# Kernel tuning notes

Hardware: AMD Instinct MI355X
Metric: run time of the kernel (lower is better)

Reference implementation:

```python
"""Two layers of a hybrid streaming encoder with parallel head groups (Hymba-style), run for two request groups with the same weights.

Each layer: h = h + W_out( concat[ mixer_A(xn), mixer_B(xn) ] ), where xn = RMSNorm(h) and one combined input projection W_in feeds both mixers.
  mixer A (short gated convolution, 1024 channels): y_A = B * conv3_causal(C * X) * silu(Z_A)
  mixer B (gated DeltaNet, 8 heads x 128): causal conv4 + SiLU on q/k/v, L2-normalised q/k, beta = sigmoid(.),
    per-head decay g = -exp(A_log) * softplus(a + dt_bias); S_t = exp(g_t) (I - beta_t k_t k_t^T) S_{t-1} + beta_t k_t v_t^T,
    o_t = S_t^T q_t (exact chunked WY form), then RMSNorm(o) * w * silu(Z_B).
16 learned meta tokens are prepended to each new stream (group i) and dropped from the output; final RMSNorm.

Inputs:
  x_prompt       (BATCH, SEQ, D_MODEL)          first frames of new streams (positions 0..SEQ-1)
  x_sample       (DEC_BATCH, DEC_SEQ, D_MODEL)  next frames of running streams (positions PAST_LEN..)
  state_conv_a   (DEPTH, DEC_BATCH, 2, 1024)    last 2 conv-input rows (C*X) of mixer A
  state_conv_qkv (DEPTH, DEC_BATCH, 3, 3072)    last 3 pre-conv q|k|v rows of mixer B
  state_delta    (DEPTH, DEC_BATCH, 8, 128, 128) gated-delta state S (key dim x value dim)
  weights: meta_tokens (16, D), norm_w (DEPTH, D), w_in (DEPTH, D, 8208), conv_a_w (DEPTH, 3, 1024),
    conv_qkv_w (DEPTH, 4, 3072), a_log (DEPTH, 8), dt_bias (DEPTH, 8), o_norm_w (DEPTH, 128),
    w_out (DEPTH, 2048, D), final_norm_w (D,)
Output tuple:
  (y_prompt (BATCH, SEQ, D_MODEL), y_sample (DEC_BATCH, DEC_SEQ, D_MODEL),
   prompt_conv_a (DEPTH, BATCH, 2, 1024), prompt_conv_qkv (DEPTH, BATCH, 3, 3072), prompt_delta (DEPTH, BATCH, 8, 128, 128),
   sample_conv_a (DEPTH, DEC_BATCH, 2, 1024), sample_conv_qkv (DEPTH, DEC_BATCH, 3, 3072), sample_delta (DEPTH, DEC_BATCH, 8, 128, 128))
"""
import math
import jax, jax.numpy as jnp
from jax import lax
import numpy as np

D_MODEL = 2048
BATCH = 4
SEQ = 8192
DEPTH = 2
DEC_BATCH = 8
DEC_SEQ = 64

CHUNK = 64
N_META = 16
D_CONV_BR = 1024
CONV_A_W = 3
N_HEADS = 8
HEAD_DIM = 128
D_DELTA = N_HEADS * HEAD_DIM
D_QKV = 3 * D_DELTA
CONV_QKV_W = 4
D_MIX = D_CONV_BR + D_DELTA
PROJ_SIZES = (D_CONV_BR, D_CONV_BR, D_CONV_BR, D_CONV_BR, D_QKV, D_DELTA, N_HEADS, N_HEADS)
D_PROJ = sum(PROJ_SIZES)
PROJ_CUTS = [int(c) for c in np.cumsum(PROJ_SIZES)[:-1]]
EPS = 1e-6


def _rmsnorm(x, w):
    xf = x.astype(jnp.float32)
    y = xf * lax.rsqrt(jnp.mean(xf * xf, axis=-1, keepdims=True) + EPS) * w.astype(jnp.float32)
    return y.astype(x.dtype)


def _l2norm(x):
    return x * lax.rsqrt(jnp.sum(x * x, axis=-1, keepdims=True) + EPS)


def _causal_conv(u_full, w):
    width = w.shape[0]
    l = u_full.shape[1] - width + 1
    out = u_full[:, 0:l] * w[0]
    for j in range(1, width):
        out = out + u_full[:, j:j + l] * w[j]
    return out


def _gdn_chunked(q, k, v, g, beta, s0, chunk):
    """Exact gated delta rule in chunked WY form.
    q, k: (B, L, H, DK) (q pre-scaled), v: (B, L, H, DV), g, beta: (B, L, H), s0: (B, H, DK, DV); L % chunk == 0.
    Returns final state (B, H, DK, DV) and outputs (B, L, H, DV)."""
    b, l, h, _ = q.shape
    n = l // chunk

    def blk(t):
        t = t.reshape((b, n, chunk, h) + t.shape[3:])
        return jnp.moveaxis(t, (1, 3), (0, 2))

    qc, kc, vc, bc = blk(q), blk(k), blk(v), blk(beta)
    gc = jnp.cumsum(blk(g), axis=-1)
    idx = jnp.arange(chunk)
    causal = idx[:, None] >= idx[None, :]
    strict = idx[:, None] > idx[None, :]
    decay = jnp.exp(jnp.where(causal, gc[..., :, None] - gc[..., None, :], -jnp.inf))
    kk = jnp.einsum('nbhid,nbhjd->nbhij', kc * bc[..., None], kc) * decay
    eye = jnp.eye(chunk, dtype=kk.dtype)
    a_mat = jnp.where(strict, kk, 0.0) + eye
    t_mat = lax.linalg.triangular_solve(a_mat, jnp.broadcast_to(eye, a_mat.shape),
                                        left_side=True, lower=True, unit_diagonal=True)
    u = jnp.einsum('nbhij,nbhjd->nbhid', t_mat, vc * bc[..., None])
    w = jnp.einsum('nbhij,nbhjd->nbhid', t_mat, kc * (bc * jnp.exp(gc))[..., None])
    qk = jnp.einsum('nbhid,nbhjd->nbhij', qc, kc) * decay

    def step(s, inp):
        q_i, k_i, u_i, w_i, g_i, qk_i = inp
        v_new = u_i - jnp.einsum('bhcd,bhde->bhce', w_i, s)
        o = (jnp.einsum('bhcd,bhde->bhce', q_i * jnp.exp(g_i)[..., None], s)
             + jnp.einsum('bhij,bhje->bhie', qk_i, v_new))
        g_last = g_i[..., -1]
        s = (s * jnp.exp(g_last)[..., None, None]
             + jnp.einsum('bhcd,bhce->bhde', k_i * jnp.exp(g_last[..., None] - g_i)[..., None], v_new))
        return s, o

    s_fin, o = lax.scan(step, s0, (qc, kc, u, w, gc, qk))
    o = jnp.moveaxis(o, (0, 2), (1, 3)).reshape(b, l, h, v.shape[-1])
    return s_fin, o


def _layer(h, conv_a_prev, conv_qkv_prev, s_prev, n_meta,
           norm_w, w_in, conv_a_w, conv_qkv_w, a_log, dt_bias, o_norm_w, w_out):
    dt = h.dtype
    f32 = jnp.float32
    b, l, _ = h.shape
    xn = _rmsnorm(h, norm_w)
    proj = jnp.einsum('bld,dp->blp', xn, w_in)
    a_b, a_c, a_x, a_z, qkv, z_b, b_logit, a_logit = jnp.split(proj, PROJ_CUTS, axis=-1)

    u_full = jnp.concatenate([conv_a_prev.astype(dt), a_c * a_x], axis=1)
    y_a = a_b * _causal_conv(u_full, conv_a_w) * jax.nn.silu(a_z)
    new_conv_a = u_full[:, -(CONV_A_W - 1):]

    qkv_full = jnp.concatenate([conv_qkv_prev.astype(dt), qkv], axis=1)
    new_conv_qkv = qkv_full[:, -(CONV_QKV_W - 1):]
    qkv_c = jax.nn.silu(_causal_conv(qkv_full, conv_qkv_w)).astype(f32)
    q, k, v = jnp.split(qkv_c, 3, axis=-1)
    q = _l2norm(q.reshape(b, l, N_HEADS, HEAD_DIM)) * (HEAD_DIM ** -0.5)
    k = _l2norm(k.reshape(b, l, N_HEADS, HEAD_DIM))
    v = v.reshape(b, l, N_HEADS, HEAD_DIM)
    beta = jax.nn.sigmoid(b_logit.astype(f32))
    g = -jnp.exp(a_log.astype(f32)) * jax.nn.softplus(a_logit.astype(f32) + dt_bias.astype(f32))
    s = s_prev.astype(f32)
    if n_meta > 0:
        s, o_meta = _gdn_chunked(q[:, :n_meta], k[:, :n_meta], v[:, :n_meta],
                                 g[:, :n_meta], beta[:, :n_meta], s, n_meta)
        s, o_rest = _gdn_chunked(q[:, n_meta:], k[:, n_meta:], v[:, n_meta:],
                                 g[:, n_meta:], beta[:, n_meta:], s, CHUNK)
        o = jnp.concatenate([o_meta, o_rest], axis=1)
    else:
        s, o = _gdn_chunked(q, k, v, g, beta, s, min(l, CHUNK))
    o = _rmsnorm(o, o_norm_w) * jax.nn.silu(z_b.astype(f32).reshape(b, l, N_HEADS, HEAD_DIM))
    y_b = o.reshape(b, l, D_DELTA).astype(dt)

    y = jnp.einsum('blm,md->bld', jnp.concatenate([y_a, y_b], axis=-1), w_out)
    return h + y, new_conv_a, new_conv_qkv, s.astype(dt)


def setup_inputs(seed: int = 0) -> dict:
    key = jax.random.key(seed)
    ks = jax.random.split(key, 16)
    f32 = jnp.float32
    nrm = jax.random.normal
    x_prompt = nrm(ks[0], (BATCH, SEQ, D_MODEL), f32)
    x_sample = nrm(ks[1], (DEC_BATCH, DEC_SEQ, D_MODEL), f32)
    state_conv_a = nrm(ks[2], (DEPTH, DEC_BATCH, CONV_A_W - 1, D_CONV_BR), f32)
    state_conv_qkv = nrm(ks[3], (DEPTH, DEC_BATCH, CONV_QKV_W - 1, D_QKV), f32)
    state_delta = 0.1 * nrm(ks[4], (DEPTH, DEC_BATCH, N_HEADS, HEAD_DIM, HEAD_DIM), f32)
    meta_tokens = nrm(ks[5], (N_META, D_MODEL), f32)
    norm_w = 1.0 + 0.02 * nrm(ks[6], (DEPTH, D_MODEL), f32)
    w_in = nrm(ks[7], (DEPTH, D_MODEL, D_PROJ), f32) * (D_MODEL ** -0.5)
    conv_a_w = nrm(ks[8], (DEPTH, CONV_A_W, D_CONV_BR), f32) * (CONV_A_W ** -0.5)
    conv_qkv_w = nrm(ks[9], (DEPTH, CONV_QKV_W, D_QKV), f32) * (CONV_QKV_W ** -0.5)
    a_log = jnp.log(jax.random.uniform(ks[10], (DEPTH, N_HEADS), f32, 1.0, 16.0))
    dt0 = jnp.exp(jax.random.uniform(ks[11], (DEPTH, N_HEADS), f32, math.log(1e-3), math.log(1e-1)))
    dt_bias = dt0 + jnp.log(-jnp.expm1(-dt0))
    o_norm_w = 1.0 + 0.02 * nrm(ks[12], (DEPTH, HEAD_DIM), f32)
    w_out = nrm(ks[13], (DEPTH, D_MIX, D_MODEL), f32) * (D_MIX ** -0.5)
    final_norm_w = 1.0 + 0.02 * nrm(ks[14], (D_MODEL,), f32)
    return {"x_prompt": x_prompt, "x_sample": x_sample,
            "state_conv_a": state_conv_a, "state_conv_qkv": state_conv_qkv, "state_delta": state_delta,
            "meta_tokens": meta_tokens, "norm_w": norm_w, "w_in": w_in, "conv_a_w": conv_a_w,
            "conv_qkv_w": conv_qkv_w, "a_log": a_log, "dt_bias": dt_bias, "o_norm_w": o_norm_w,
            "w_out": w_out, "final_norm_w": final_norm_w}


def reference(x_prompt, x_sample, state_conv_a, state_conv_qkv, state_delta,
              meta_tokens, norm_w, w_in, conv_a_w, conv_qkv_w, a_log, dt_bias, o_norm_w,
              w_out, final_norm_w):
    dt = x_prompt.dtype
    b = x_prompt.shape[0]
    meta = jnp.broadcast_to(meta_tokens.astype(dt)[None], (b, N_META, D_MODEL))
    hp = jnp.concatenate([meta, x_prompt], axis=1)
    hs = x_sample
    zero_a = jnp.zeros((b, CONV_A_W - 1, D_CONV_BR), dt)
    zero_qkv = jnp.zeros((b, CONV_QKV_W - 1, D_QKV), dt)
    zero_s = jnp.zeros((b, N_HEADS, HEAD_DIM, HEAD_DIM), jnp.float32)
    p_a, p_qkv, p_s, s_a, s_qkv, s_s = [], [], [], [], [], []
    for layer in range(DEPTH):
        wts = (norm_w[layer], w_in[layer], conv_a_w[layer], conv_qkv_w[layer],
               a_log[layer], dt_bias[layer], o_norm_w[layer], w_out[layer])
        hp, ca, cq, st = _layer(hp, zero_a, zero_qkv, zero_s, N_META, *wts)
        p_a.append(ca); p_qkv.append(cq); p_s.append(st)
        hs, ca, cq, st = _layer(hs, state_conv_a[layer], state_conv_qkv[layer], state_delta[layer], 0, *wts)
        s_a.append(ca); s_qkv.append(cq); s_s.append(st)
    y_prompt = _rmsnorm(hp[:, N_META:], final_norm_w)
    y_sample = _rmsnorm(hs, final_norm_w)
    return (y_prompt, y_sample, jnp.stack(p_a), jnp.stack(p_qkv), jnp.stack(p_s),
            jnp.stack(s_a), jnp.stack(s_qkv), jnp.stack(s_s))
```

## Files before the change

kernel.hip:

```cpp
#include <hip/hip_runtime.h>
#include <hip/hip_bf16.h>
#include <hip/hip_cooperative_groups.h>
#include <cstdio>
namespace cg = cooperative_groups;

typedef unsigned short u16;
using bf16x8 = __attribute__((ext_vector_type(8))) short;
using f32x4 = __attribute__((ext_vector_type(4))) float;

constexpr int DM = 2048;
constexpr int NP = 8208;
constexpr int NPP = 8448;
constexpr int TP = 8208;
constexpr int ROWS_P = 4 * TP;
constexpr int ROWS = ROWS_P + 512;
constexpr int ROWSP = 33536;
constexpr int NCHUNK = 524;
constexpr int NITEM = NCHUNK * 8;
constexpr float EPS = 1e-6f;

constexpr long OFF_WTIN = 0;
constexpr long OFF_WTOUT = OFF_WTIN + 2L * NPP * DM * 2;
constexpr long OFF_HB = OFF_WTOUT + 2L * DM * DM * 2;
constexpr long OFF_PROJ = OFF_HB + (long)ROWSP * DM * 2;
// ... 40 lines not shown
  o[2] = __uint_as_float(v.y << 16); o[3] = __uint_as_float(v.y & 0xffff0000u);
}
__device__ __forceinline__ void unpack8(uint4 v, float* o) {
  o[0] = __uint_as_float(v.x << 16); o[1] = __uint_as_float(v.x & 0xffff0000u);
  o[2] = __uint_as_float(v.y << 16); o[3] = __uint_as_float(v.y & 0xffff0000u);
  o[4] = __uint_as_float(v.z << 16); o[5] = __uint_as_float(v.z & 0xffff0000u);
  o[6] = __uint_as_float(v.w << 16); o[7] = __uint_as_float(v.w & 0xffff0000u);
}
__device__ __forceinline__ float silu_f(float x) { return x * __frcp_rn(1.f + __expf(-x)); }
__device__ __forceinline__ f32x4 mfma16(bf16x8 a, bf16x8 b, f32x4 c) {
  return __builtin_amdgcn_mfma_f32_16x16x32_bf16(a, b, c, 0, 0, 0);
}
__device__ __forceinline__ bf16x8 ldfrag(const u16* base, int stride, int row, int k) {
  return *reinterpret_cast<const bf16x8*>(base + row * stride + k);
}

__device__ __forceinline__ void l2_touch(const void* ptr) {
  (void)ptr;
}
__device__ __forceinline__ unsigned touch_ld(const void* ptr) { return *reinterpret_cast<const unsigned*>(ptr); }
__device__ __forceinline__ void touch_use(unsigned& acc, unsigned v) { asm volatile("v_add_u32 %0, %0, %1" : "+v"(acc) : "v"(v)); }

__device__ __forceinline__ f32x4 mm16(const float* X, int xr, int xc, const float* Y, int yr, int yc, int kn, int fr, int fq) {
  f32x4 c = {0.f, 0.f, 0.f, 0.f};
  for (int k0 = 0; k0 < kn; k0 += 4) {
    const float a = X[(xr + fr) * 68 + xc + k0 + fq];
    const float b = Y[(yr + k0 + fq) * 68 + yc + fr];
    c = __builtin_amdgcn_mfma_f32_16x16x4f32(a, b, c, 0, 0, 0);
  }
  return c;
}

__device__ __forceinline__ void transpose_tiles(const float* __restrict__ src, u16* __restrict__ dst, const float* __restrict__ scale,
                                                int nsrc, int ntile_n, unsigned char* smem) {
  float* tile = (float*)smem;
  const int tid = opaque_tid();
  const int ntiles = 32 * ntile_n;
  for (int t = blockIdx.x; t < ntiles; t += gridDim.x) {
    const int kt = t & 31, nt = t >> 5;
    const int k0 = kt * 64, n0 = nt * 64;
    {
      const int nl = tid & 63, kb = tid >> 6;
#pragma unroll
      for (int it = 0; it < 8; ++it) {
        const int kl = kb + it * 8;
        const int n = n0 + nl;
        float v = 0.f;
        if (n < nsrc) v = src[(long)(k0 + kl) * nsrc + n] * (scale ? scale[k0 + kl] : 1.f);
        tile[kl * 65 + nl] = v;
      }
    }
    __syncthreads();
    {
      const int nl = tid >> 3, kg = tid & 7;
      float v[8];
#pragma unroll
      for (int e = 0; e < 8; ++e) v[e] = tile[(kg * 8 + e) * 65 + nl];
      uint4 o;
      o.x = pack2(v[0], v[1]); o.y = pack2(v[2], v[3]); o.z = pack2(v[4], v[5]); o.w = pack2(v[6], v[7]);
      *reinterpret_cast<uint4*>(dst + (long)(n0 + nl) * DM + k0 + kg * 8) = o;
    }
    __syncthreads();
  }
}

__device__ __forceinline__ void phase_prep(const Params& p, unsigned char* smem) {
  const int tid = opaque_tid(), wv = tid >> 6, lane = tid & 63;
  u16* hb = (u16*)(p.ws + OFF_HB);
  float* sumsq = (float*)(p.ws + OFF_SUMSQ);
  for (int r = blockIdx.x * 8 + wv; r < ROWSP; r += gridDim.x * 8) {
    const float* src = nullptr;
    if (r < ROWS_P) {
      const int b = r / TP, t = r - b * TP;
      src = (t < 16) ? (p.meta + (long)t * DM) : (p.xp + ((long)b * 8192 + (t - 16)) * DM);
    } else if (r < ROWS) {
      src = p.xs + (long)(r - ROWS_P) * DM;
    }
    float ss = 0.f;
#pragma unroll
    for (int i = 0; i < 8; ++i) {
      const int c = (i * 64 + lane) * 4;
      float4 v = make_float4(0.f, 0.f, 0.f, 0.f);
      if (src) v = *reinterpret_cast<const float4*>(src + c);
      ss += v.x * v.x + v.y * v.y + v.z * v.z + v.w * v.w;
      *reinterpret_cast<uint2*>(hb + (long)r * DM + c) = pack4(v.x, v.y, v.z, v.w);
    }
#pragma unroll
    for (int o = 32; o > 0; o >>= 1) ss += __shfl_xor(ss, o);
    if (lane == 0) sumsq[r] = ss;
  }
  for (long i = (long)blockIdx.x * 512 + tid; i < 2L * ROWSP; i += (long)gridDim.x * 512) sumsq[ROWSP + i] = 0.f;
  for (int l = 0; l < 2; ++l) {
    transpose_tiles(p.win + (long)l * DM * NP, (u16*)(p.ws + OFF_WTIN) + (long)l * NPP * DM, p.normw + l * DM, NP, NPP / 64, smem);
    transpose_tiles(p.wout + (long)l * DM * DM, (u16*)(p.ws + OFF_WTOUT) + (long)l * DM * DM, nullptr, DM, DM / 64, smem);
  }
}

constexpr int BM = 256, BK = 64, HALF = 128, HT = HALF * BK;

__device__ __forceinline__ int lds_byte(int r, int c) {
  int st = (r >> 4) * 2 + (c >> 5), rr = r & 15, cc = c & 31, ob = rr * 64 + cc * 2;
  return st * 1024 + (ob ^ (((ob >> 9) & 1) << 5));
}
__device__ __forceinline__ void stage_rc(int b, int& R, int& C) {
  int st = b / 1024, sb = b % 1024, swz = sb ^ (((sb >> 9) & 1) << 5);
  R = (st >> 1) * 16 + swz / 64; C = (st & 1) * 32 + (swz % 64) / 2;
}

template <int EPI>
__device__ __forceinline__ void gemm_phase(const Params& p, int layer, unsigned char* smem) {
  typedef __hip_bfloat16 bf16;
  bf16* shm = (bf16*)smem;
  const bf16* A = (const bf16*)(p.ws + (EPI == 1 ? OFF_HB : OFF_YMIX));
  const bf16* Bt = (EPI == 1) ? (const bf16*)(p.ws + OFF_WTIN) + (long)layer * NPP * DM
                              : (const bf16*)(p.ws + OFF_WTOUT) + (long)layer * DM * DM;
  constexpr int K = DM;
  constexpr int nM = ROWSP / BM;
  constexpr int nN = (EPI == 1) ? NPP / BM : DM / BM;
  constexpr int WGM = 4;
  constexpr int nwg = nM * nN;
#define SA(b, h) (shm + ((b) * 2 + (h)) * HT)
#define SB(b, h) (shm + (4 + (b) * 2 + (h)) * HT)
#define OA(b, h) ((((b) * 2 + (h)) * HT) * 2)
#define OB(b, h) (((4 + (b) * 2 + (h)) * HT) * 2)
#define STAGE(PO, BASE, br, kt) do { const char* _ub = (const char*)(BASE) + ((long)(br) * K + (long)(kt) * BK) * 2; \
      asm volatile("s_add_u32 m0, %0, %3\n\ts_nop 0\n\tglobal_load_lds_dwordx4 %1, %2" :: "s"(ldsw), "v"(soff0), "s"(_ub), "n"(PO) : "memory", "scc"); \
      asm volatile("s_add_u32 m0, %0, %3\n\ts_nop 0\n\tglobal_load_lds_dwordx4 %1, %2" :: "s"(ldsw), "v"(soff1), "s"(_ub), "n"((PO) + 8192) : "memory", "scc"); } while (0)
#define LDA(dst, b, h) for (int m = 0; m < 4; ++m) for (int k = 0; k < 2; ++k) \
// ... 98 lines not shown
#pragma unroll
        for (int n = 0; n < 2; ++n) {
          const int tok = ecol + bj * HALF + wc * 32 + n * 16 + fr;
          float* dst = nullptr;
          if (EPI == 3) {
            if (tok < ROWS_P) {
              const int b = tok / TP, t = tok - b * TP;
              if (t >= 16) dst = p.out + ((long)b * 8192 + (t - 16)) * DM;
            } else if (tok < ROWS) {
              dst = p.out + YS_OFF + (long)(tok - ROWS_P) * DM;
            }
          }
          u16* hrow = hb + (long)tok * DM;
          float rsum = 0.f;
#pragma unroll
          for (int ai = 0; ai < 2; ++ai)
#pragma unroll
            for (int m = 0; m < 4; ++m) {
              const int n0 = erow + ai * HALF + wr * 64 + m * 16 + fq * 4;
              float r4[4];
              unpack4(*reinterpret_cast<const uint2*>(hrow + n0), r4);
              float v[4];
#pragma unroll
              for (int j = 0; j < 4; ++j) { v[j] = acc[ai][bj][m][n][j] + r4[j]; rsum += v[j] * v[j]; }
              if (EPI == 2) *reinterpret_cast<uint2*>(hrow + n0) = pack4(v[0], v[1], v[2], v[3]);
              else if (dst) *reinterpret_cast<float4*>(dst + n0) = make_float4(v[0], v[1], v[2], v[3]);
            }
          rsum += __shfl_xor(rsum, 16); rsum += __shfl_xor(rsum, 32);
          if (fq == 0) atomicAdd(&sumsq[tok], rsum);
        }
    }
  }
  __syncthreads();
#undef TILE_RC
#undef SA
#undef SB
#undef OA
#undef OB
#undef STAGE
#undef LDA
#undef LDB
#undef MMA
}

__device__ __forceinline__ void chunk_geom(int cid, int& row0, int& nvalid, int& prevmode, int& sidx, bool& lastc) {
  if (cid < 516) {
    const int s = cid / 129, c = cid - s * 129;
    sidx = s; lastc = (c == 128);
    if (c == 0) { row0 = s * TP; nvalid = 16; prevmode = 0; }
    else { row0 = s * TP + 16 + (c - 1) * 64; nvalid = 64; prevmode = 1; }
  } else {
    sidx = cid - 516; row0 = ROWS_P + sidx * 64; nvalid = 64; prevmode = 2; lastc = true;
  }
}

__device__ __forceinline__ long item_slot(int cid, int h) {
  if (cid < 516) { const int s = cid / 129, c = cid - s * 129; return (long)((s * 8 + h) * 129 + c); }
  return (long)(4128 + (cid - 516) * 8 + h);
}

__device__ __forceinline__ void chunk_prep(const Params& p, int layer, int item, unsigned char* smem) {
  const int tid = opaque_tid() & 511, wv = __builtin_amdgcn_readfirstlane(tid >> 6), lane = tid & 63, fr = lane & 15, fq = lane >> 4;
  const int cid = item >> 3, h = item & 7;
  int row0, nvalid, prevmode, sidx; bool lastc;
  chunk_geom(cid, row0, nvalid, prevmode, sidx, lastc);
  u16* sKB = (u16*)smem;
  u16* sK = sKB + 64 * 136;
  u16* sQ = sK + 64 * 136;
  u16* sVBT = sQ + 64 * 136;
  u16* sKBGT = sVBT + 128 * 72;
  u16* sT = sKBGT + 128 * 72;
  float* sA = (float*)(sT + 64 * 72);
  float* sBeta = sA + 64 * 68;
  float* sGc = sBeta + 64;
  u16* sKPT = (u16*)(sGc + 64);
  float* sTf = (float*)smem;
  float* sY = sTf + 64 * 68;
  int zoff;
  asm volatile("v_mov_b32 %0, 0" : "=v"(zoff));
  const u16* proj = (const u16*)(p.ws + OFF_PROJ);
  const long slot = item_slot(cid, h);
  u16* Wd = (u16*)((unsigned char*)p.out) + slot * 24576;
  u16* QG = Wd + 8192;
  u16* KPT = Wd + 16384;
  u16* UTd = (u16*)(p.ws + OFF_QK) + slot * 12288;
  u16* QKd = UTd + 8192;
  float* EGL = (float*)(p.ws + OFF_EGL);

  unsigned tch = 0;
  {
    const int nitem = item + gridDim.x;
    if (nitem < NITEM) {
      int nrow0, nnv, npm, nsi; bool nl;
      chunk_geom(nitem >> 3, nrow0, nnv, npm, nsi, nl);
      const int nh = nitem & 7;
      if (tid < 402) {
        const int r = tid / 6, m6 = tid - r * 6;
        tch = touch_ld(proj + (long)(nrow0 - 3 + r) * NP + 4096 + (m6 >> 1) * 1024 + nh * 128 + (m6 & 1) * 64);
      } else if (tid >= 448) {
        tch = touch_ld(proj + (long)(nrow0 + (tid - 448)) * NP + 8192 + nh);
      }
    }
  }
  if (wv == 0) {
    float beta = 0.f, g = 0.f;
    if (lane < nvalid) {
      const long rb = (long)(row0 + lane) * NP;
      const float bl = bf2f(proj[rb + 8192 + h]);
      const float al = bf2f(proj[rb + 8200 + h]) + p.dtb[layer * 8 + h];
      beta = 1.f / (1.f + expf(-bl));
      const float sp = (al > 20.f) ? al : log1pf(expf(al));
      g = -expf(p.alog[layer * 8 + h]) * sp;
    }
    float gc = g;
#pragma unroll
    for (int o = 1; o < 64; o <<= 1) { const float t = __shfl_up(gc, o); if (lane >= o) gc += t; }
    sBeta[lane] = beta; sGc[lane] = gc;
  }

  const int rg = tid >> 5, cg = tid & 31, i0 = rg * 4, d0 = cg * 4;
  float qv[4][4], kv[4][4], vv[4][4];
#pragma unroll
  for (int mat = 0; mat < 3; ++mat) {
    const int ch = mat * 1024 + h * 128 + d0;
    const int colbase = 4096 + ch;
// ... 196 lines not shown
      o.x = pack2(v[0], v[1]); o.y = pack2(v[2], v[3]); o.z = pack2(v[4], v[5]); o.w = pack2(v[6], v[7]);
      *reinterpret_cast<uint4*>(sT + i * 72 + j0) = o;
    }
  }
  __syncthreads();
  {
    const int ib = wv >> 1;
#pragma unroll
    for (int x = 0; x < 4; ++x) {
      const int dvb = (wv & 1) * 4 + x;
      f32x4 c = {0.f, 0.f, 0.f, 0.f};
#pragma unroll
      for (int kk = 0; kk < 2; ++kk)
        c = mfma16(ldfrag(sT, 72, ib * 16 + fr, kk * 32 + fq * 8), ldfrag(sVBT, 72, dvb * 16 + fr, kk * 32 + fq * 8), c);
      *reinterpret_cast<uint2*>(UTd + (((dvb * 4 + ib) * 64 + lane) << 2)) = pack4(c[0], c[1], c[2], c[3]);
    }
#pragma unroll
    for (int ib2 = 0; ib2 < 4; ++ib2) {
      f32x4 c = {0.f, 0.f, 0.f, 0.f};
#pragma unroll
      for (int kk = 0; kk < 2; ++kk)
        c = mfma16(ldfrag(sKBGT, 72, wv * 16 + fr, kk * 32 + fq * 8), ldfrag(sT, 72, ib2 * 16 + fr, kk * 32 + fq * 8), c);
      *reinterpret_cast<uint2*>(Wd + ((((ib2 * 4 + (wv >> 1)) * 64) + ((wv & 1) * 2 + (fq >> 1)) * 16 + fr) << 3) + (fq & 1) * 4) = pack4(c[0], c[1], c[2], c[3]);
    }
  }
  __syncthreads();
  {
    unsigned tacc = 0;
    touch_use(tacc, tch);
    if (tacc == 0x9e3779b9u) ((volatile float*)EGL)[NITEM + 9] = 1.f;
  }
}

__device__ __forceinline__ void gdn_scan(const Params& p, int layer, int widx, unsigned char* smem) {
  const int tid = opaque_tid() & 511, wv = __builtin_amdgcn_readfirstlane(tid >> 6), lane = tid & 63, fr = lane & 15, fq = lane >> 4;
  const bool is_prompt = widx < 128;
  int s, h, sl, nsteps, cid0;
  if (is_prompt) { s = widx >> 5; h = (widx >> 2) & 7; sl = widx & 3; nsteps = 129; cid0 = s * 129; }
  else { const int j = widx - 128; s = j >> 5; h = (j >> 2) & 7; sl = j & 3; nsteps = 1; cid0 = 516 + s; }
  const int dv0 = sl * 32;
  u16* sST = (u16*)smem;
  u16* sVT = sST + 32 * 136;
  u16* sO = sVT + 32 * 72;
  const u16* R1g = (const u16*)((const unsigned char*)p.out);
  const u16* R2g = (const u16*)(p.ws + OFF_QK);
  const float* EGL = (const float*)(p.ws + OFF_EGL);
  const long slot0 = item_slot(cid0, h);
  const int rowbase = is_prompt ? s * TP : ROWS_P + s * 64;
  u16* ymix = (u16*)(p.ws + OFF_YMIX);

  f32x4 accS[2];
#pragma unroll
  for (int nb = 0; nb < 2; ++nb) {
    if (is_prompt) { accS[nb][0] = 0.f; accS[nb][1] = 0.f; accS[nb][2] = 0.f; accS[nb][3] = 0.f; }
    else {
      const float4 v = *reinterpret_cast<const float4*>(p.sdel + ((long)(layer * 8 + s) * 8 + h) * 16384 + (wv * 16 + fr) * 128 + dv0 + nb * 16 + fq * 4);
      accS[nb][0] = v.x; accS[nb][1] = v.y; accS[nb][2] = v.z; accS[nb][3] = v.w;
    }
#pragma unroll
    for (int r = 0; r < 4; ++r) sST[(nb * 16 + fq * 4 + r) * 136 + wv * 16 + fr] = f2bf(accS[nb][r]);
  }
  __syncthreads();
  const int part = wv >> 2;
  const int ib = wv & 3;
  int zoff;
  asm volatile("v_mov_b32 %0, 0" : "=v"(zoff));
#define LDS_BAR() asm volatile("s_waitcnt lgkmcnt(0)\n\ts_barrier" ::: "memory")
// ... 24 lines not shown
    f32x4 c0 = {0.f, 0.f, 0.f, 0.f}, c1 = {0.f, 0.f, 0.f, 0.f}; \
    _Pragma("unroll") for (int kk = 0; kk < 4; ++kk) { \
      c0 = mfma16(F[kk], ldfrag(sST, 136, fr, kk * 32 + fq * 8), c0); \
      c1 = mfma16(F[kk], ldfrag(sST, 136, 16 + fr, kk * 32 + fq * 8), c1); } \
    if (part == 0) { \
      float u0[4], u1[4]; \
      unpack4(UU0, u0); unpack4(UU1, u1); \
      *reinterpret_cast<uint2*>(sVT + fr * 72 + ib * 16 + fq * 4) = pack4(u0[0] - c0[0], u0[1] - c0[1], u0[2] - c0[2], u0[3] - c0[3]); \
      *reinterpret_cast<uint2*>(sVT + (16 + fr) * 72 + ib * 16 + fq * 4) = pack4(u1[0] - c1[0], u1[1] - c1[1], u1[2] - c1[2], u1[3] - c1[3]); } \
    LDS_BAR(); \
    _Pragma("unroll") for (int nb = 0; nb < 2; ++nb) { \
      f32x4 c = accS[nb]; \
      c[0] *= EGLV; c[1] *= EGLV; c[2] *= EGLV; c[3] *= EGLV; \
      _Pragma("unroll") for (int kk = 0; kk < 2; ++kk) \
        c = mfma16(ldfrag(sVT, 72, nb * 16 + fr, kk * 32 + fq * 8), KPF[kk], c); \
      accS[nb] = c; \
      _Pragma("unroll") for (int r = 0; r < 4; ++r) sST[(nb * 16 + fq * 4 + r) * 136 + wv * 16 + fr] = f2bf(c[r]); } \
    if (part == 1) { \
      _Pragma("unroll") for (int kk = 0; kk < 2; ++kk) { \
        c0 = mfma16(G[kk], ldfrag(sVT, 72, fr, kk * 32 + fq * 8), c0); \
        c1 = mfma16(G[kk], ldfrag(sVT, 72, 16 + fr, kk * 32 + fq * 8), c1); } \
      _Pragma("unroll") for (int r = 0; r < 4; ++r) { \
        sO[(ib * 16 + fq * 4 + r) * 40 + fr] = f2bf(c0[r]); \
        sO[(ib * 16 + fq * 4 + r) * 40 + 16 + fr] = f2bf(c1[r]); } } \
    LDS_BAR(); \
    prow0 = row0; pnv = nvalid; } while (0)
  bf16x8 fA[4], gA[2], kpfA[2]; uint2 u0A, u1A; float eglA;
  bf16x8 fB[4], gB[2], kpfB[2]; uint2 u0B, u1B; float eglB;
  bf16x8 fC[4], gC[2], kpfC[2]; uint2 u0C, u1C; float eglC;
  int prow0 = 0, pnv = 0;
  SCAN_LOAD(slot0, fA, gA, kpfA, u0A, u1A, eglA);
  SCAN_LOAD(slot0 + min(1, nsteps - 1), fB, gB, kpfB, u0B, u1B, eglB);
  for (int step = 0; step < nsteps; step += 3) {
    SCAN_STEP(step, fA, gA, kpfA, u0A, u1A, eglA, fC, gC, kpfC, u0C, u1C, eglC);
    if (step + 1 < nsteps) SCAN_STEP(step + 1, fB, gB, kpfB, u0B, u1B, eglB, fA, gA, kpfA, u0A, u1A, eglA);
    if (step + 2 < nsteps) SCAN_STEP(step + 2, fC, gC, kpfC, u0C, u1C, eglC, fB, gB, kpfB, u0B, u1B, eglB);
  }
  SCAN_FLUSH(prow0, pnv);
#undef SCAN_STEP
#undef SCAN_FLUSH
#undef SCAN_LOAD
  float* dst = p.out + (is_prompt ? PD_OFF + ((long)(layer * 4 + s) * 8 + h) * 16384 : SD_OFF + ((long)(layer * 8 + s) * 8 + h) * 16384);
#pragma unroll
  for (int nb = 0; nb < 2; ++nb)
    *reinterpret_cast<float4*>(dst + (wv * 16 + fr) * 128 + dv0 + nb * 16 + fq * 4) = make_float4(accS[nb][0], accS[nb][1], accS[nb][2], accS[nb][3]);
  __syncthreads();
}

constexpr int NUNIT = 4 * 513 + 32;
__device__ __forceinline__ void mixer_a_group(const Params& p, int layer, int ug) {
  const int tid = opaque_tid() & 511;
  const int uid = ug * 4 + (tid >> 7);
  if (uid >= NUNIT) return;
  const int c0 = (tid & 127) * 8;
  int row0, sidx; bool first, last, samp;
  if (uid < 2052) { sidx = uid / 513; const int k = uid - sidx * 513; row0 = sidx * TP + 16 * k; first = (k == 0); last = (k == 512); samp = false; }
  else { const int v = uid - 2052; sidx = v >> 2; const int k = v & 3; row0 = ROWS_P + sidx * 64 + 16 * k; first = (k == 0); last = (k == 3); samp = true; }
  const u16* proj = (const u16*)(p.ws + OFF_PROJ);
  u16* ymix = (u16*)(p.ws + OFF_YMIX);
  float w0[8], w1[8], w2[8], um2[8], um1[8];
  {
    const float* cw = p.cvaw + (long)layer * 3 * 1024 + c0;
#pragma unroll
    for (int e = 0; e < 8; ++e) { w0[e] = cw[e]; w1[e] = cw[1024 + e]; w2[e] = cw[2048 + e]; }
  }
  if (first) {
// ... 71 lines not shown
    float y[8];
#pragma unroll
    for (int e = 0; e < 8; ++e) y[e] = o[e] * rs * w[e] * silu_f(z[e]);
    uint4 ov;
    ov.x = pack2(y[0], y[1]); ov.y = pack2(y[2], y[3]); ov.z = pack2(y[4], y[5]); ov.w = pack2(y[6], y[7]);
    *reinterpret_cast<uint4*>(op) = ov;
  }
}

__device__ __forceinline__ void phase_final(const Params& p) {
  const int tid = opaque_tid() & 511, wv = tid >> 6, lane = tid & 63;
  const float* sumsq = (const float*)(p.ws + OFF_SUMSQ) + 2L * ROWSP;
  for (int r = blockIdx.x * 8 + wv; r < ROWS; r += gridDim.x * 8) {
    float* dst;
    if (r < ROWS_P) {
      const int b = r / TP, t = r - b * TP;
      if (t < 16) continue;
      dst = p.out + ((long)b * 8192 + (t - 16)) * DM;
    } else {
      dst = p.out + YS_OFF + (long)(r - ROWS_P) * DM;
    }
    const float rs = rsqrtf(sumsq[r] * (1.f / DM) + EPS);
#pragma unroll
    for (int i = 0; i < 8; ++i) {
      const int c = (i * 64 + lane) * 4;
      float4 v = *reinterpret_cast<const float4*>(dst + c);
      const float4 w = *reinterpret_cast<const float4*>(p.fnw + c);
      v.x *= rs * w.x; v.y *= rs * w.y; v.z *= rs * w.z; v.w *= rs * w.w;
      *reinterpret_cast<float4*>(dst + c) = v;
    }
  }
}

#define XB_TMO      128
#define XB_XCNT(j)  (256  + 64 * (j))
#define XB_XSUB(j)  (1280 + 64 * (j))
#define XB_XGEN(j)  (2304 + 64 * (j))
#define XB_TOP      3328
#define XB_TOPGEN   3392
#define XCD_BAR_WORDS 3456
#define XB_SPIN_CAP (1u << 18)
#define LAS __attribute__((address_space(3)))
__device__ __forceinline__ unsigned xb_ld(unsigned* p)              { return __hip_atomic_load(p, __ATOMIC_RELAXED, __HIP_MEMORY_SCOPE_AGENT); }
__device__ __forceinline__ unsigned xb_add(unsigned* p, unsigned v) { return __hip_atomic_fetch_add(p, v, __ATOMIC_RELAXED, __HIP_MEMORY_SCOPE_AGENT); }
__device__ __forceinline__ unsigned xb_xcc_id() { return (unsigned)__builtin_amdgcn_s_getreg((3 << 11) | 20) & 0xFu; }
#define XB_SPIN(cond, bar) do { unsigned _sp = 0; while (cond) { __builtin_amdgcn_s_sleep(1); \
    if ((++_sp & 255u) == 0u) { if (xb_ld(&(bar)[XB_TMO])) break; if (_sp > XB_SPIN_CAP) { atomicAdd(&(bar)[XB_TMO], 1u); break; } } } } while (0)
struct XcdBarrier { unsigned* bar; unsigned x; volatile LAS unsigned* st; };
__device__ __forceinline__ XcdBarrier xcd_barrier_post(unsigned* bar, volatile LAS unsigned* st) {
  XcdBarrier b; b.bar = bar; b.x = xb_xcc_id(); b.st = st;
  if (threadIdx.x == 0) (void)xb_add(&bar[XB_XCNT(b.x)], 1u);
  return b;
}
__device__ __forceinline__ void xcd_barrier_complete(unsigned* bar, unsigned x, unsigned& nloc, unsigned& nx) {
  const unsigned G = gridDim.x * gridDim.y * gridDim.z;
  unsigned sum, cnt, mine, sp = 0u;
  for (;;) {
    sum = 0u; cnt = 0u; mine = 0u;
#pragma unroll
    for (unsigned j = 0; j < 16; ++j) { const unsigned c = xb_ld(&bar[XB_XCNT(j)]); sum += c; cnt += (c > 0u) ? 1u : 0u; mine = (j == x) ? c : mine; }
    if (sum == G) break;
    __builtin_amdgcn_s_sleep(1);
    if ((++sp & 255u) == 0u) { if (xb_ld(&bar[XB_TMO])) break; if (sp > XB_SPIN_CAP) { atomicAdd(&bar[XB_TMO], 1u); break; } }
  }
  nloc = mine > 0u ? mine : 1u; nx = cnt > 0u ? cnt : 1u;
}
__device__ __forceinline__ void xcd_barrier(const XcdBarrier& b) {
  asm volatile("s_waitcnt vmcnt(0)" ::: "memory");
  __syncthreads();
  if (threadIdx.x == 0) {
    unsigned* bar = b.bar;
    __builtin_amdgcn_s_waitcnt(0);
    unsigned nloc = b.st[0], nx = b.st[1];
    if (nloc == 0u) { xcd_barrier_complete(bar, b.x, nloc, nx); b.st[0] = nloc; b.st[1] = nx; }
    const unsigned old = xb_add(&bar[XB_XSUB(b.x)], 1u);
    const unsigned gen = old / nloc;
    if (old + 1u == (gen + 1u) * nloc) {
      __builtin_amdgcn_fence(__ATOMIC_RELEASE, "agent");
      asm volatile("s_waitcnt vmcnt(0)" ::: "memory");
      const unsigned og = xb_add(&bar[XB_TOP], 1u);
      const unsigned tg = og / nx;
      if (og + 1u == (tg + 1u) * nx) xb_add(&bar[XB_TOPGEN], 1u);
      else XB_SPIN(xb_ld(&bar[XB_TOPGEN]) == tg, bar);
      __builtin_amdgcn_fence(__ATOMIC_ACQUIRE, "agent");
      xb_add(&bar[XB_XGEN(b.x)], 1u);
      asm volatile("s_waitcnt vmcnt(0)" ::: "memory");
    } else {
      XB_SPIN(xb_ld(&bar[XB_XGEN(b.x)]) == gen, bar);
      __builtin_amdgcn_fence(__ATOMIC_ACQUIRE, "agent");
      asm volatile("s_waitcnt vmcnt(0)" ::: "memory");
    }
  }
  __syncthreads();
}

typedef const __attribute__((address_space(4))) Params* CParamsPtr;
__device__ __forceinline__ Params ldparams(CParamsPtr q) {
#if defined(__HIP_DEVICE_COMPILE__)
  asm volatile("" : "+s"(q));
  Params r;
  r.xp = q->xp; r.xs = q->xs; r.sca = q->sca; r.scq = q->scq; r.sdel = q->sdel; r.meta = q->meta; r.normw = q->normw; r.win = q->win;
  r.cvaw = q->cvaw; r.cvqw = q->cvqw; r.alog = q->alog; r.dtb = q->dtb; r.onw = q->onw; r.wout = q->wout; r.fnw = q->fnw;
  r.out = q->out; r.ws = q->ws;
  return r;
#else
  return Params{};
#endif
}

__global__ void __launch_bounds__(512) mega(Params p_unused) {
  extern __shared__ __attribute__((aligned(16))) unsigned char smem[];
  cg::grid_group grid = cg::this_grid();
  CParamsPtr kp = (CParamsPtr)__builtin_amdgcn_kernarg_segment_ptr();
  volatile LAS unsigned* xst = (volatile LAS unsigned*)(smem + 147440);
  if (threadIdx.x < 2) xst[threadIdx.x] = 0u;
  __syncthreads();
  XcdBarrier xb;
  { const Params p = ldparams(kp); xb = xcd_barrier_post((unsigned*)(p.ws + OFF_BAR), xst); }
  { const Params p = ldparams(kp); phase_prep(p, smem); }
  grid.sync();
  for (int layer = 0; layer < 2; ++layer) {
    { const Params p = ldparams(kp); gemm_phase<1>(p, layer, smem); }
    xcd_barrier(xb);
    { const Params p = ldparams(kp); for (int item = blockIdx.x; item < NITEM; item += gridDim.x) chunk_prep(p, layer, item, smem); }
    xcd_barrier(xb);
    {
      const Params p = ldparams(kp);
      const int G = gridDim.x, b = blockIdx.x;
      if (G >= 256) {
        if (b < 128) gdn_scan(p, layer, (((b & 7) + 8 * (b >> 5)) << 2) + ((b >> 3) & 3), smem);
        else {
          if (b < 256) { gdn_scan(p, layer, b, smem); gdn_scan(p, layer, b + 128, smem); }
          for (int ug = b - 128; ug < (NUNIT + 3) / 4; ug += G - 128) mixer_a_group(p, layer, ug);
        }
      } else {
        for (int w = b; w < 384; w += G) gdn_scan(p, layer, w, smem);
        for (int ug = b; ug < (NUNIT + 3) / 4; ug += G) mixer_a_group(p, layer, ug);
      }
    }
    xcd_barrier(xb);
    { const Params p = ldparams(kp); phase_post(p, layer); }
    xcd_barrier(xb);
    { const Params p = ldparams(kp); if (layer == 0) gemm_phase<2>(p, layer, smem); else gemm_phase<3>(p, layer, smem); }
    xcd_barrier(xb);
  }
  { const Params p = ldparams(kp); phase_final(p); }
}

extern "C" void kernel_launch(void* const* d_in, const int* in_sizes, int n_in,
                              void* d_out, int out_size, void* d_ws, size_t ws_size,
                              hipStream_t stream) {
  constexpr size_t kLds = 147456;
  static int grid_blocks = 0;
  if (!grid_blocks) {
    int dev = 0, cus = 0, per_cu = 0;
    (void)hipGetDevice(&dev);
    (void)hipDeviceGetAttribute(&cus, hipDeviceAttributeMultiprocessorCount, dev);
    (void)hipFuncSetAttribute((const void*)mega, hipFuncAttributeMaxDynamicSharedMemorySize, (int)kLds);
    (void)hipOccupancyMaxActiveBlocksPerMultiprocessor(&per_cu, (const void*)mega, 512, kLds);
    if (per_cu < 1) per_cu = 1;
    grid_blocks = cus * per_cu;
    if (ws_size < (size_t)WS_END) fprintf(stderr, "workspace too small: %zu < %ld\n", ws_size, WS_END);
  }
  Params p{};
  p.xp = (const float*)d_in[0]; p.xs = (const float*)d_in[1]; p.sca = (const float*)d_in[2]; p.scq = (const float*)d_in[3];
  p.sdel = (const float*)d_in[4]; p.meta = (const float*)d_in[5]; p.normw = (const float*)d_in[6]; p.win = (const float*)d_in[7];
  p.cvaw = (const float*)d_in[8]; p.cvqw = (const float*)d_in[9]; p.alog = (const float*)d_in[10]; p.dtb = (const float*)d_in[11];
  p.onw = (const float*)d_in[12]; p.wout = (const float*)d_in[13]; p.fnw = (const float*)d_in[14];
  p.out = (float*)d_out; p.ws = (unsigned char*)d_ws;
// ... 6 lines not shown
```

Before: 4.369 ms.

## Overlap chunk prep tail with GDN scan and defer layer-1 weight transpose

When the grid has at least 256 blocks, the chunk-prep phase now covers only the first 110 chunks of each prompt stream. The remaining chunks are prepared by the non-scan blocks while the scan blocks start, and a mid-scan barrier at step 108 makes sure they are ready before being consumed. The layer-1 weight transposes move out of the prep phase into the idle blocks at the tail of the layer-0 output GEMM. The aim is to hide the prep and transpose work behind other phases, at the cost of an extra grid barrier and more intricate work partitioning that could deadlock or race if the counts are wrong.

Result: faster. 4.276 ms (-2.1%).

```diff
diff --git a/kernel.hip b/kernel.hip
--- a/kernel.hip
+++ b/kernel.hip
@@ -96,11 +96,11 @@
 }
 
 __device__ __forceinline__ void transpose_tiles(const float* __restrict__ src, u16* __restrict__ dst, const float* __restrict__ scale,
-                                                int nsrc, int ntile_n, unsigned char* smem) {
+                                                int nsrc, int ntile_n, unsigned char* smem, int widx, int wcnt) {
   float* tile = (float*)smem;
   const int tid = opaque_tid();
   const int ntiles = 32 * ntile_n;
-  for (int t = blockIdx.x; t < ntiles; t += gridDim.x) {
+  for (int t = widx; t < ntiles; t += wcnt) {
     const int kt = t & 31, nt = t >> 5;
     const int k0 = kt * 64, n0 = nt * 64;
     {
@@ -154,10 +154,8 @@
     if (lane == 0) sumsq[r] = ss;
   }
   for (long i = (long)blockIdx.x * 512 + tid; i < 2L * ROWSP; i += (long)gridDim.x * 512) sumsq[ROWSP + i] = 0.f;
-  for (int l = 0; l < 2; ++l) {
-    transpose_tiles(p.win + (long)l * DM * NP, (u16*)(p.ws + OFF_WTIN) + (long)l * NPP * DM, p.normw + l * DM, NP, NPP / 64, smem);
-    transpose_tiles(p.wout + (long)l * DM * DM, (u16*)(p.ws + OFF_WTOUT) + (long)l * DM * DM, nullptr, DM, DM / 64, smem);
-  }
+  transpose_tiles(p.win, (u16*)(p.ws + OFF_WTIN), p.normw, NP, NPP / 64, smem, blockIdx.x, gridDim.x);
+  transpose_tiles(p.wout, (u16*)(p.ws + OFF_WTOUT), nullptr, DM, DM / 64, smem, blockIdx.x, gridDim.x);
 }
 
 constexpr int BM = 256, BK = 64, HALF = 128, HT = HALF * BK;
@@ -322,6 +320,17 @@
     }
   }
   __syncthreads();
+  if (EPI == 2) {
+    const int rem = nwg % gdim;
+    const int widx = (vb >= rem) ? vb - rem : -1, wcnt = gdim - rem;
+    if (wcnt <= 0) {
+      transpose_tiles(p.win + (long)DM * NP, (u16*)(p.ws + OFF_WTIN) + (long)NPP * DM, p.normw + DM, NP, NPP / 64, smem, vb, gdim);
+      transpose_tiles(p.wout + (long)DM * DM, (u16*)(p.ws + OFF_WTOUT) + (long)DM * DM, nullptr, DM, DM / 64, smem, vb, gdim);
+    } else if (widx >= 0) {
+      transpose_tiles(p.win + (long)DM * NP, (u16*)(p.ws + OFF_WTIN) + (long)NPP * DM, p.normw + DM, NP, NPP / 64, smem, widx, wcnt);
+      transpose_tiles(p.wout + (long)DM * DM, (u16*)(p.ws + OFF_WTOUT) + (long)DM * DM, nullptr, DM, DM / 64, smem, widx, wcnt);
+    }
+  }
 #undef TILE_RC
 #undef SA
 #undef SB
@@ -333,6 +342,68 @@
 #undef MMA
 }
 
+#define XB_TMO      128
+#define XB_XCNT(j)  (256  + 64 * (j))
+#define XB_XSUB(j)  (1280 + 64 * (j))
+#define XB_XGEN(j)  (2304 + 64 * (j))
+#define XB_TOP      3328
+#define XB_TOPGEN   3392
+#define XCD_BAR_WORDS 3456
+#define XB_SPIN_CAP (1u << 18)
+#define LAS __attribute__((address_space(3)))
+__device__ __forceinline__ unsigned xb_ld(unsigned* p)              { return __hip_atomic_load(p, __ATOMIC_RELAXED, __HIP_MEMORY_SCOPE_AGENT); }
+__device__ __forceinline__ unsigned xb_add(unsigned* p, unsigned v) { return __hip_atomic_fetch_add(p, v, __ATOMIC_RELAXED, __HIP_MEMORY_SCOPE_AGENT); }
+__device__ __forceinline__ unsigned xb_xcc_id() { return (unsigned)__builtin_amdgcn_s_getreg((3 << 11) | 20) & 0xFu; }
+#define XB_SPIN(cond, bar) do { unsigned _sp = 0; while (cond) { __builtin_amdgcn_s_sleep(1); \
+    if ((++_sp & 255u) == 0u) { if (xb_ld(&(bar)[XB_TMO])) break; if (_sp > XB_SPIN_CAP) { atomicAdd(&(bar)[XB_TMO], 1u); break; } } } } while (0)
+struct XcdBarrier { unsigned* bar; unsigned x; volatile LAS unsigned* st; };
+__device__ __forceinline__ XcdBarrier xcd_barrier_post(unsigned* bar, volatile LAS unsigned* st) {
+  XcdBarrier b; b.bar = bar; b.x = xb_xcc_id(); b.st = st;
+  if (threadIdx.x == 0) (void)xb_add(&bar[XB_XCNT(b.x)], 1u);
+  return b;
+}
+__device__ __forceinline__ void xcd_barrier_complete(unsigned* bar, unsigned x, unsigned& nloc, unsigned& nx) {
+  const unsigned G = gridDim.x * gridDim.y * gridDim.z;
+  unsigned sum, cnt, mine, sp = 0u;
+  for (;;) {
+    sum = 0u; cnt = 0u; mine = 0u;
+#pragma unroll
+    for (unsigned j = 0; j < 16; ++j) { const unsigned c = xb_ld(&bar[XB_XCNT(j)]); sum += c; cnt += (c > 0u) ? 1u : 0u; mine = (j == x) ? c : mine; }
+    if (sum == G) break;
+    __builtin_amdgcn_s_sleep(1);
+    if ((++sp & 255u) == 0u) { if (xb_ld(&bar[XB_TMO])) break; if (sp > XB_SPIN_CAP) { atomicAdd(&bar[XB_TMO], 1u); break; } }
+  }
+  nloc = mine > 0u ? mine : 1u; nx = cnt > 0u ? cnt : 1u;
+}
+__device__ __forceinline__ void xcd_barrier(const XcdBarrier& b) {
+  asm volatile("s_waitcnt vmcnt(0)" ::: "memory");
+  __syncthreads();
+  if (threadIdx.x == 0) {
+    unsigned* bar = b.bar;
+    __builtin_amdgcn_s_waitcnt(0);
+    unsigned nloc = b.st[0], nx = b.st[1];
+    if (nloc == 0u) { xcd_barrier_complete(bar, b.x, nloc, nx); b.st[0] = nloc; b.st[1] = nx; }
+    const unsigned old = xb_add(&bar[XB_XSUB(b.x)], 1u);
+    const unsigned gen = old / nloc;
+    if (old + 1u == (gen + 1u) * nloc) {
+      __builtin_amdgcn_fence(__ATOMIC_RELEASE, "agent");
+      asm volatile("s_waitcnt vmcnt(0)" ::: "memory");
+      const unsigned og = xb_add(&bar[XB_TOP], 1u);
+      const unsigned tg = og / nx;
+      if (og + 1u == (tg + 1u) * nx) xb_add(&bar[XB_TOPGEN], 1u);
+      else XB_SPIN(xb_ld(&bar[XB_TOPGEN]) == tg, bar);
+      __builtin_amdgcn_fence(__ATOMIC_ACQUIRE, "agent");
+      xb_add(&bar[XB_XGEN(b.x)], 1u);
+      asm volatile("s_waitcnt vmcnt(0)" ::: "memory");
+    } else {
+      XB_SPIN(xb_ld(&bar[XB_XGEN(b.x)]) == gen, bar);
+      __builtin_amdgcn_fence(__ATOMIC_ACQUIRE, "agent");
+      asm volatile("s_waitcnt vmcnt(0)" ::: "memory");
+    }
+  }
+  __syncthreads();
+}
+
 __device__ __forceinline__ void chunk_geom(int cid, int& row0, int& nvalid, int& prevmode, int& sidx, bool& lastc) {
   if (cid < 516) {
     const int s = cid / 129, c = cid - s * 129;
@@ -349,7 +420,7 @@
   return (long)(4128 + (cid - 516) * 8 + h);
 }
 
-__device__ __forceinline__ void chunk_prep(const Params& p, int layer, int item, unsigned char* smem) {
+__device__ __forceinline__ void chunk_prep(const Params& p, int layer, int item, int nitem, unsigned char* smem) {
   const int tid = opaque_tid() & 511, wv = __builtin_amdgcn_readfirstlane(tid >> 6), lane = tid & 63, fr = lane & 15, fq = lane >> 4;
   const int cid = item >> 3, h = item & 7;
   int row0, nvalid, prevmode, sidx; bool lastc;
@@ -379,8 +450,7 @@
 
   unsigned tch = 0;
   {
-    const int nitem = item + gridDim.x;
-    if (nitem < NITEM) {
+    if (nitem >= 0) {
       int nrow0, nnv, npm, nsi; bool nl;
       chunk_geom(nitem >> 3, nrow0, nnv, npm, nsi, nl);
       const int nh = nitem & 7;
@@ -643,7 +713,7 @@
   }
 }
 
-__device__ __forceinline__ void gdn_scan(const Params& p, int layer, int widx, unsigned char* smem) {
+__device__ __forceinline__ void gdn_scan(const Params& p, int layer, int widx, unsigned char* smem, const XcdBarrier* xbp, int csplit) {
   const int tid = opaque_tid() & 511, wv = __builtin_amdgcn_readfirstlane(tid >> 6), lane = tid & 63, fr = lane & 15, fq = lane >> 4;
   const bool is_prompt = widx < 128;
   int s, h, sl, nsteps, cid0;
@@ -734,6 +804,7 @@
   SCAN_LOAD(slot0, fA, gA, kpfA, u0A, u1A, eglA);
   SCAN_LOAD(slot0 + min(1, nsteps - 1), fB, gB, kpfB, u0B, u1B, eglB);
   for (int step = 0; step < nsteps; step += 3) {
+    if (xbp && step == csplit) xcd_barrier(*xbp);
     SCAN_STEP(step, fA, gA, kpfA, u0A, u1A, eglA, fC, gC, kpfC, u0C, u1C, eglC);
     if (step + 1 < nsteps) SCAN_STEP(step + 1, fB, gB, kpfB, u0B, u1B, eglB, fA, gA, kpfA, u0A, u1A, eglA);
     if (step + 2 < nsteps) SCAN_STEP(step + 2, fC, gC, kpfC, u0C, u1C, eglC, fB, gB, kpfB, u0B, u1B, eglB);
@@ -871,68 +942,6 @@
   }
 }
 
-#define XB_TMO      128
-#define XB_XCNT(j)  (256  + 64 * (j))
-#define XB_XSUB(j)  (1280 + 64 * (j))
-#define XB_XGEN(j)  (2304 + 64 * (j))
-#define XB_TOP      3328
-#define XB_TOPGEN   3392
-#define XCD_BAR_WORDS 3456
-#define XB_SPIN_CAP (1u << 18)
-#define LAS __attribute__((address_space(3)))
-__device__ __forceinline__ unsigned xb_ld(unsigned* p)              { return __hip_atomic_load(p, __ATOMIC_RELAXED, __HIP_MEMORY_SCOPE_AGENT); }
-__device__ __forceinline__ unsigned xb_add(unsigned* p, unsigned v) { return __hip_atomic_fetch_add(p, v, __ATOMIC_RELAXED, __HIP_MEMORY_SCOPE_AGENT); }
-__device__ __forceinline__ unsigned xb_xcc_id() { return (unsigned)__builtin_amdgcn_s_getreg((3 << 11) | 20) & 0xFu; }
-#define XB_SPIN(cond, bar) do { unsigned _sp = 0; while (cond) { __builtin_amdgcn_s_sleep(1); \
-    if ((++_sp & 255u) == 0u) { if (xb_ld(&(bar)[XB_TMO])) break; if (_sp > XB_SPIN_CAP) { atomicAdd(&(bar)[XB_TMO], 1u); break; } } } } while (0)
-struct XcdBarrier { unsigned* bar; unsigned x; volatile LAS unsigned* st; };
-__device__ __forceinline__ XcdBarrier xcd_barrier_post(unsigned* bar, volatile LAS unsigned* st) {
-  XcdBarrier b; b.bar = bar; b.x = xb_xcc_id(); b.st = st;
-  if (threadIdx.x == 0) (void)xb_add(&bar[XB_XCNT(b.x)], 1u);
-  return b;
-}
-__device__ __forceinline__ void xcd_barrier_complete(unsigned* bar, unsigned x, unsigned& nloc, unsigned& nx) {
-  const unsigned G = gridDim.x * gridDim.y * gridDim.z;
-  unsigned sum, cnt, mine, sp = 0u;
-  for (;;) {
-    sum = 0u; cnt = 0u; mine = 0u;
-#pragma unroll
-    for (unsigned j = 0; j < 16; ++j) { const unsigned c = xb_ld(&bar[XB_XCNT(j)]); sum += c; cnt += (c > 0u) ? 1u : 0u; mine = (j == x) ? c : mine; }
-    if (sum == G) break;
-    __builtin_amdgcn_s_sleep(1);
-    if ((++sp & 255u) == 0u) { if (xb_ld(&bar[XB_TMO])) break; if (sp > XB_SPIN_CAP) { atomicAdd(&bar[XB_TMO], 1u); break; } }
-  }
-  nloc = mine > 0u ? mine : 1u; nx = cnt > 0u ? cnt : 1u;
-}
-__device__ __forceinline__ void xcd_barrier(const XcdBarrier& b) {
-  asm volatile("s_waitcnt vmcnt(0)" ::: "memory");
-  __syncthreads();
-  if (threadIdx.x == 0) {
-    unsigned* bar = b.bar;
-    __builtin_amdgcn_s_waitcnt(0);
-    unsigned nloc = b.st[0], nx = b.st[1];
-    if (nloc == 0u) { xcd_barrier_complete(bar, b.x, nloc, nx); b.st[0] = nloc; b.st[1] = nx; }
-    const unsigned old = xb_add(&bar[XB_XSUB(b.x)], 1u);
-    const unsigned gen = old / nloc;
-    if (old + 1u == (gen + 1u) * nloc) {
-      __builtin_amdgcn_fence(__ATOMIC_RELEASE, "agent");
-      asm volatile("s_waitcnt vmcnt(0)" ::: "memory");
-      const unsigned og = xb_add(&bar[XB_TOP], 1u);
-      const unsigned tg = og / nx;
-      if (og + 1u == (tg + 1u) * nx) xb_add(&bar[XB_TOPGEN], 1u);
-      else XB_SPIN(xb_ld(&bar[XB_TOPGEN]) == tg, bar);
-      __builtin_amdgcn_fence(__ATOMIC_ACQUIRE, "agent");
-      xb_add(&bar[XB_XGEN(b.x)], 1u);
-      asm volatile("s_waitcnt vmcnt(0)" ::: "memory");
-    } else {
-      XB_SPIN(xb_ld(&bar[XB_XGEN(b.x)]) == gen, bar);
-      __builtin_amdgcn_fence(__ATOMIC_ACQUIRE, "agent");
-      asm volatile("s_waitcnt vmcnt(0)" ::: "memory");
-    }
-  }
-  __syncthreads();
-}
-
 typedef const __attribute__((address_space(4))) Params* CParamsPtr;
 __device__ __forceinline__ Params ldparams(CParamsPtr q) {
 #if defined(__HIP_DEVICE_COMPILE__)
@@ -961,19 +970,49 @@
   for (int layer = 0; layer < 2; ++layer) {
     { const Params p = ldparams(kp); gemm_phase<1>(p, layer, smem); }
     xcd_barrier(xb);
-    { const Params p = ldparams(kp); for (int item = blockIdx.x; item < NITEM; item += gridDim.x) chunk_prep(p, layer, item, smem); }
+    const bool split = gridDim.x >= 256;
+    const int cprep = split ? 110 : 129, csplit = 108;
+    {
+      const Params p = ldparams(kp);
+      const int per_s = cprep * 8, na = 4 * per_s + 64;
+      for (int idx = blockIdx.x; idx < na; idx += gridDim.x) {
+        int it[2];
+#pragma unroll
+        for (int q = 0; q < 2; ++q) {
+          const int ix = idx + q * (int)gridDim.x;
+          if (ix >= na) it[q] = -1;
+          else if (ix < 4 * per_s) { const int s_ = ix / per_s, r_ = ix - s_ * per_s; it[q] = (s_ * 129 + (r_ >> 3)) * 8 + (r_ & 7); }
+          else { const int r_ = ix - 4 * per_s; it[q] = (516 + (r_ >> 3)) * 8 + (r_ & 7); }
+        }
+        chunk_prep(p, layer, it[0], it[1], smem);
+      }
+    }
     xcd_barrier(xb);
     {
       const Params p = ldparams(kp);
       const int G = gridDim.x, b = blockIdx.x;
-      if (G >= 256) {
-        if (b < 128) gdn_scan(p, layer, (((b & 7) + 8 * (b >> 5)) << 2) + ((b >> 3) & 3), smem);
+      if (split) {
+        if (b < 128) gdn_scan(p, layer, (((b & 7) + 8 * (b >> 5)) << 2) + ((b >> 3) & 3), smem, &xb, csplit);
         else {
-          if (b < 256) { gdn_scan(p, layer, b, smem); gdn_scan(p, layer, b + 128, smem); }
-          for (int ug = b - 128; ug < (NUNIT + 3) / 4; ug += G - 128) mixer_a_group(p, layer, ug);
+          if (b < 256) { gdn_scan(p, layer, b, smem, nullptr, 0); gdn_scan(p, layer, b + 128, smem, nullptr, 0); }
+          const int per_b = (129 - cprep) * 8, nb = 4 * per_b, W = G - 128;
+          for (int idx = b - 128; idx < nb; idx += W) {
+            int it[2];
+#pragma unroll
+            for (int q = 0; q < 2; ++q) {
+              const int ix = idx + q * W;
+              if (ix >= nb) it[q] = -1;
+              else { const int s_ = ix / per_b, r_ = ix - s_ * per_b; it[q] = (s_ * 129 + cprep + (r_ >> 3)) * 8 + (r_ & 7); }
+            }
+            chunk_prep(p, layer, it[0], it[1], smem);
+          }
+          constexpr int UGT = (NUNIT + 3) / 4, UG1 = (UGT * 9) / 20;
+          for (int ug = b - 128; ug < UG1; ug += W) mixer_a_group(p, layer, ug);
+          xcd_barrier(xb);
+          for (int ug = UG1 + b - 128; ug < UGT; ug += W) mixer_a_group(p, layer, ug);
         }
       } else {
-        for (int w = b; w < 384; w += G) gdn_scan(p, layer, w, smem);
+        for (int w = b; w < 384; w += G) gdn_scan(p, layer, w, smem, nullptr, 0);
         for (int ug = b; ug < (NUNIT + 3) / 4; ug += G) mixer_a_group(p, layer, ug);
       }
     }
```
